# Performance work log

Hardware: AMD Instinct MI355X
Metric: run time of the kernel (lower is better)

Reference implementation:

```python
import math
import jax, jax.numpy as jnp
from jax import lax

D_MODEL = 1024
BATCH = 16
SEQ = 2048
DEPTH = 4
DEC_BATCH = 2
DEC_SEQ = 8192

PLE_DIM = 256
SSD_WIDTH = D_MODEL // 2
SSD_HEAD_DIM = 64
SSD_HEADS = SSD_WIDTH // SSD_HEAD_DIM
SSD_GROUPS = 2
SSD_STATE = 128
SSD_CONV = 3
SSD_CHUNK = 128
S5_WIDTH = D_MODEL // 4
S5_GROUP = 16
S5_GROUPS = S5_WIDTH // S5_GROUP
S5_STATE = 64
SGU_WIDTH = D_MODEL // 4
SGU_HEAD_DIM = 64
SGU_HEADS = SGU_WIDTH // SGU_HEAD_DIM
SGU_CHUNK = 128
D_FF = ((8 * D_MODEL // 3) + 127) // 128 * 128
FFN_CONV = 3
EPS = 1e-6

SSD_XBC = SSD_WIDTH + 2 * SSD_GROUPS * SSD_STATE
O_Z = 0
O_XBC = O_Z + SSD_WIDTH
O_DT = O_XBC + SSD_XBC
O_S5 = O_DT + 2 * SSD_HEADS
O_SGU = O_S5 + S5_WIDTH
IN_WIDTH = O_SGU + 2 * SGU_WIDTH


F32 = jnp.float32


def rmsnorm(x, w):
    xf = x.astype(F32)
    y = xf * lax.rsqrt(jnp.mean(xf * xf, axis=-1, keepdims=True) + EPS) * w.astype(F32)
    return y.astype(x.dtype)


def layernorm(x, w, b):
    xf = x.astype(F32)
    mu = jnp.mean(xf, axis=-1, keepdims=True)
    xc = xf - mu
    var = jnp.mean(xc * xc, axis=-1, keepdims=True)
    return xc * lax.rsqrt(var + 1e-5) * w.astype(F32) + b.astype(F32)


def dwconv_centred(x, w, b):
    k_w = w.shape[0]
    pad = k_w // 2
    seq = x.shape[1]
    xp = jnp.pad(x, ((0, 0), (pad, k_w - 1 - pad), (0, 0)))
    out = b
    for k in range(k_w):
        out = out + xp[:, k:k + seq] * w[k]
    return out


def ssd_scan(x, dt, a, b_in, c_in):
    bsz, seq, n_h, p_dim = x.shape
    n_g, n_s = b_in.shape[2], b_in.shape[3]
    n_r = n_h // n_g
    n_c = seq // SSD_CHUNK
    xr = (x * dt[..., None]).reshape(bsz, n_c, SSD_CHUNK, n_g, n_r, p_dim)
    adt = jnp.moveaxis((dt * a).reshape(bsz, n_c, SSD_CHUNK, n_g, n_r), 2, -1)
    cs = jnp.cumsum(adt, axis=-1)
    br = b_in.reshape(bsz, n_c, SSD_CHUNK, n_g, n_s)
    cr = c_in.reshape(bsz, n_c, SSD_CHUNK, n_g, n_s)
    lower = jnp.tril(jnp.ones((SSD_CHUNK, SSD_CHUNK), dtype=bool))
    diff = cs[..., :, None] - cs[..., None, :]
    lmat = jnp.exp(jnp.where(lower, diff, -jnp.inf))
    cb = jnp.einsum('bclgn,bcsgn->bcgls', cr, br)
    y_diag = jnp.einsum('bcgls,bcgrls,bcsgrp->bclgrp', cb, lmat, xr)
    decay = jnp.exp(cs[..., -1:] - cs)
    states = jnp.einsum('bclgn,bcgrl,bclgrp->bcgrpn', br, decay, xr)
    chunk_decay = jnp.exp(cs[..., -1])

    def step(h, inp):
        s, d = inp
        return h * d[..., None, None] + s, h

    h0 = jnp.zeros((bsz, n_g, n_r, p_dim, n_s), F32)
    _, states_in = lax.scan(step, h0, (jnp.moveaxis(states, 1, 0), jnp.moveaxis(chunk_decay, 1, 0)))
    states_in = jnp.moveaxis(states_in, 0, 1)
    y_off = jnp.einsum('bclgn,bcgrpn,bcgrl->bclgrp', cr, states_in, jnp.exp(cs))
    return (y_diag + y_off).reshape(bsz, seq, n_h, p_dim)


def ssd_mixer(z, xbc, dt_raw, conv_w, conv_b, dt_bias, a_log, d_skip, norm_w):
    bsz, seq, _ = z.shape
    xbc = jax.nn.silu(dwconv_centred(xbc.astype(F32), conv_w.astype(F32), conv_b.astype(F32)))
    gn = SSD_GROUPS * SSD_STATE
    xs = xbc[..., :SSD_WIDTH].reshape(bsz, seq, SSD_HEADS, SSD_HEAD_DIM)
    bs = xbc[..., SSD_WIDTH:SSD_WIDTH + gn].reshape(bsz, seq, SSD_GROUPS, SSD_STATE)
    cs = xbc[..., SSD_WIDTH + gn:].reshape(bsz, seq, SSD_GROUPS, SSD_STATE)
    dt = jax.nn.softplus(dt_raw.astype(F32).reshape(bsz, seq, 2, SSD_HEADS) + dt_bias.astype(F32))
    a = -jnp.exp(a_log.astype(F32))
    flip = lambda t: jnp.flip(t, axis=1)
    y_f = ssd_scan(xs, dt[:, :, 0], a[0], bs, cs)
    y_b = flip(ssd_scan(flip(xs), flip(dt[:, :, 1]), a[1], flip(bs), flip(cs)))
    y = (y_f + y_b + d_skip.astype(F32)[:, None] * xs).reshape(bsz, seq, SSD_WIDTH)
    y = y * jax.nn.silu(z.astype(F32))
    return rmsnorm(y, norm_w)


def complex_linear_combine(e1, e2):
    a1r, a1i, b1r, b1i = e1
    a2r, a2i, b2r, b2i = e2
    return (a2r * a1r - a2i * a1i,
            a2r * a1i + a2i * a1r,
            a2r * b1r - a2i * b1i + b2r,
            a2r * b1i + a2i * b1r + b2i)


def s5_mixer(u, lam_re, lam_im, log_step, b_re, b_im, c_re, c_im, d_skip, glu_w, glu_b):
    bsz, seq, width = u.shape
    uf = u.astype(F32)
    ug = uf.reshape(bsz, seq, S5_GROUPS, S5_GROUP)
    br, bi = b_re.astype(F32), b_im.astype(F32)
    cr, ci = c_re.astype(F32), c_im.astype(F32)
    y = uf * d_skip.astype(F32)
    for k, rev in ((0, False), (1, True)):
        step = jnp.exp(log_step[k].astype(F32))[:, None]
        lr, li = lam_re[k].astype(F32), lam_im[k].astype(F32)
        mag = jnp.exp(lr * step)
        ab_re, ab_im = mag * jnp.cos(li * step), mag * jnp.sin(li * step)
        den = lr * lr + li * li
        f_re = ((ab_re - 1.0) * lr + ab_im * li) / den
        f_im = (ab_im * lr - (ab_re - 1.0) * li) / den
        bb_re = f_re[..., None] * br - f_im[..., None] * bi
        bb_im = f_re[..., None] * bi + f_im[..., None] * br
        bu_re = jnp.einsum('blgi,gpi->blgp', ug, bb_re)
        bu_im = jnp.einsum('blgi,gpi->blgp', ug, bb_im)
        a_re = jnp.broadcast_to(ab_re, bu_re.shape)
        a_im = jnp.broadcast_to(ab_im, bu_im.shape)
        _, _, s_re, s_im = lax.associative_scan(
            complex_linear_combine, (a_re, a_im, bu_re, bu_im), reverse=rev, axis=1)
        y_dir = jnp.einsum('blgp,gip->blgi', s_re, cr) - jnp.einsum('blgp,gip->blgi', s_im, ci)
        y = y + y_dir.reshape(bsz, seq, width)
    y = jax.nn.gelu(y)
    return y * jax.nn.sigmoid(y @ glu_w.astype(F32) + glu_b.astype(F32))


def sgu_mixer(uv, norm_w, norm_b, w_s, b_s):
    bsz, seq, _ = uv.shape
    uv = jax.nn.gelu(uv.astype(F32))
    u, v = uv[..., :SGU_WIDTH], uv[..., SGU_WIDTH:]
    v = layernorm(v, norm_w, norm_b)
    vr = v.reshape(bsz, seq // SGU_CHUNK, SGU_CHUNK, SGU_HEADS, SGU_HEAD_DIM)
    mixed = jnp.einsum('hts,bcshd->bcthd', w_s.astype(F32), vr) + jnp.transpose(b_s.astype(F32))[:, :, None]
    return u * mixed.reshape(bsz, seq, SGU_WIDTH)


def encoder(x, p, norm_mix, w_in, ssd_conv_w, ssd_conv_b, ssd_dt_bias, ssd_a_log, ssd_d, ssd_norm,
            s5_lambda_re, s5_lambda_im, s5_log_step, s5_b_re, s5_b_im, s5_c_re, s5_c_im, s5_d,
            s5_glu_w, s5_glu_b, s5_out_norm, sgu_norm_w, sgu_norm_b, sgu_w, sgu_b, sgu_out_norm,
            w_out, norm_ffn, ffn_w_up, ffn_conv_w, ffn_conv_b, ffn_w_down,
            ple_proj, ple_norm, ple_gate_w, final_norm):
    for i in range(DEPTH):
        h = rmsnorm(x, norm_mix[i])
        proj = h @ w_in[i]
        y_ssd = ssd_mixer(proj[..., O_Z:O_XBC], proj[..., O_XBC:O_DT], proj[..., O_DT:O_S5],
                          ssd_conv_w[i], ssd_conv_b[i], ssd_dt_bias[i], ssd_a_log[i], ssd_d[i], ssd_norm[i])
        y_s5 = rmsnorm(s5_mixer(proj[..., O_S5:O_SGU], s5_lambda_re[i], s5_lambda_im[i], s5_log_step[i],
                                s5_b_re[i], s5_b_im[i], s5_c_re[i], s5_c_im[i], s5_d[i],
                                s5_glu_w[i], s5_glu_b[i]), s5_out_norm[i])
        y_sgu = rmsnorm(sgu_mixer(proj[..., O_SGU:], sgu_norm_w[i], sgu_norm_b[i], sgu_w[i], sgu_b[i]),
                        sgu_out_norm[i])
        mix = jnp.concatenate([y_ssd, y_s5, y_sgu], axis=-1).astype(x.dtype)
        x = x + mix @ w_out[i]
        h = rmsnorm(x, norm_ffn[i])
        up = dwconv_centred(h @ ffn_w_up[i], ffn_conv_w[i], ffn_conv_b[i])
        gate, val = up[..., :D_FF], up[..., D_FF:]
        x = x + (jax.nn.silu(gate) * val) @ ffn_w_down[i]
        e = p[i] @ ple_proj[i]
        g = jax.nn.sigmoid(rmsnorm(x, ple_norm[i]) @ ple_gate_w[i])
        x = x + g * e
    return rmsnorm(x, final_norm)


def setup_inputs(seed: int = 0) -> dict:
    key = jax.random.key(seed)
    keys = jax.random.split(key, 64)
    counter = [0]

    def nk():
        counter[0] += 1
        return keys[counter[0] - 1]

    def nrm(shape, scale):
        return scale * jax.random.normal(nk(), shape, F32)

    def gain(shape):
        return 1.0 + nrm(shape, 0.02)

    def log_uniform(shape, lo, hi):
        return jax.random.uniform(nk(), shape, F32, minval=math.log(lo), maxval=math.log(hi))

    L = DEPTH
    ssd_dt = jnp.exp(log_uniform((L, 2, SSD_HEADS), 1e-3, 1e-1))
    lam_im = jnp.broadcast_to(math.pi * jnp.arange(S5_STATE, dtype=F32), (L, 2, S5_GROUPS, S5_STATE))
    return {
        "x_prompt": nrm((BATCH, SEQ, D_MODEL), 1.0),
        "x_sample": nrm((DEC_BATCH, DEC_SEQ, D_MODEL), 1.0),
        "p_prompt": nrm((DEPTH, BATCH, SEQ, PLE_DIM), 1.0),
        "p_sample": nrm((DEPTH, DEC_BATCH, DEC_SEQ, PLE_DIM), 1.0),
        "norm_mix": gain((L, D_MODEL)),
        "w_in": nrm((L, D_MODEL, IN_WIDTH), D_MODEL ** -0.5),
        "ssd_conv_w": nrm((L, SSD_CONV, SSD_XBC), SSD_CONV ** -0.5),
        "ssd_conv_b": nrm((L, SSD_XBC), 0.01),
        "ssd_dt_bias": ssd_dt + jnp.log(-jnp.expm1(-ssd_dt)),
        "ssd_a_log": jnp.log(jax.random.uniform(nk(), (L, 2, SSD_HEADS), F32, minval=1.0, maxval=16.0)),
        "ssd_d": gain((L, SSD_HEADS)),
        "ssd_norm": gain((L, SSD_WIDTH)),
        "s5_lambda_re": -0.5 + nrm((L, 2, S5_GROUPS, S5_STATE), 0.01),
        "s5_lambda_im": lam_im,
        "s5_log_step": log_uniform((L, 2, S5_GROUPS), 1e-3, 1e-1),
        "s5_b_re": nrm((L, S5_GROUPS, S5_STATE, S5_GROUP), (2 * S5_GROUP) ** -0.5),
        "s5_b_im": nrm((L, S5_GROUPS, S5_STATE, S5_GROUP), (2 * S5_GROUP) ** -0.5),
        "s5_c_re": nrm((L, S5_GROUPS, S5_GROUP, S5_STATE), S5_STATE ** -0.5),
        "s5_c_im": nrm((L, S5_GROUPS, S5_GROUP, S5_STATE), S5_STATE ** -0.5),
        "s5_d": nrm((L, S5_WIDTH), 1.0),
        "s5_glu_w": nrm((L, S5_WIDTH, S5_WIDTH), S5_WIDTH ** -0.5),
        "s5_glu_b": nrm((L, S5_WIDTH), 0.01),
        "s5_out_norm": gain((L, S5_WIDTH)),
        "sgu_norm_w": gain((L, SGU_WIDTH)),
        "sgu_norm_b": nrm((L, SGU_WIDTH), 0.01),
        "sgu_w": nrm((L, SGU_HEADS, SGU_CHUNK, SGU_CHUNK), SGU_CHUNK ** -0.5),
        "sgu_b": gain((L, SGU_HEADS, SGU_CHUNK)),
        "sgu_out_norm": gain((L, SGU_WIDTH)),
        "w_out": nrm((L, D_MODEL, D_MODEL), D_MODEL ** -0.5),
        "norm_ffn": gain((L, D_MODEL)),
# ... rest of the reference not shown
```

## Files before the change

kernel.hip:

```cpp
#include <hip/hip_runtime.h>
#include <hip/hip_cooperative_groups.h>
#include <cstdio>
#include <cstdint>
namespace cg = cooperative_groups;
#ifndef SINGLE_LAUNCH
#define SINGLE_LAUNCH 1
#endif
namespace pg8 {
#define PG8_LAS __attribute__((address_space(3)))
typedef unsigned short bf16_t;
typedef short bf16x8 __attribute__((ext_vector_type(8)));
typedef float f32x4 __attribute__((ext_vector_type(4)));
typedef unsigned u32x4 __attribute__((ext_vector_type(4)));
constexpr int BM = 256, BK = 64, HALF = 128, HTB = HALF * BK * 2  , STAGE_BYTES = 8 * HTB, NXCD = 8, WGM = 8;

__host__ __device__ __forceinline__ int lds_byte(int r, int c) { const int st = (r >> 4) * 2 + (c >> 5), rr = r & 15, cc = c & 31, ob = rr * 64 + cc * 2; return st * 1024 + (ob ^ (((ob >> 9) & 1) << 5)); }
__host__ __device__ __forceinline__ void stage_rc(int b, int& R, int& C) { const int st = b / 1024, sb = b % 1024, swz = sb ^ (((sb >> 9) & 1) << 5); R = (st >> 1) * 16 + swz / 64; C = (st & 1) * 32 + (swz % 64) / 2; }
__host__ __device__ __forceinline__ int perm32(int rho) { const int n = rho >> 4, i = rho & 15; return 8 * (i >> 2) + 4 * n + (i & 3); }

struct Unit { int pm, pn; };
struct Gemm { const bf16_t* A; const bf16_t* Bt; int M, N, K; };

struct StaticOrder {
    int nM, nN, nwg, G, c;
// ... 152 lines not shown
constexpr size_t W_WOUT = W_WIN + (size_t)INP * 1024 * 2;
constexpr size_t W_WUP = W_WOUT + (size_t)1024 * 1024 * 2;
constexpr size_t W_WDOWN = W_WUP + (size_t)UPW * 1024 * 2;
constexpr size_t W_WP = W_WDOWN + (size_t)1024 * DFF * 2;
constexpr size_t W_WG = W_WP + (size_t)1024 * 256 * 2;
constexpr size_t W_GLU = W_WG + (size_t)1024 * 1024 * 2;
constexpr size_t W_SGU = W_GLU + (size_t)256 * 256 * 2;
constexpr size_t W_PBF = W_SGU + (size_t)4 * 128 * 128 * 2;
constexpr size_t W_DT = W_PBF + (size_t)M_TOK * 256 * 2;
constexpr size_t W_PARTA = W_DT + (size_t)M_TOK * 16 * 4;
constexpr size_t W_PARTB = W_PARTA + (size_t)M_TOK * 16 * 4;
constexpr size_t W_SSQ = W_PARTB + (size_t)M_TOK * 16 * 4;
constexpr size_t W_DECAY = W_SSQ + (size_t)M_TOK * 2 * 4;
constexpr size_t W_HLOC = W_DECAY + (size_t)NCHUNK * 16 * 4;
constexpr size_t W_HIN = W_HLOC + (size_t)NCHUNK * 2 * 16 * 64 * 8;
constexpr size_t W_AB = W_HIN + (size_t)NCHUNK * 2 * 16 * 64 * 8;
constexpr size_t W_ABL = W_AB + (size_t)2 * 16 * 64 * 8;
constexpr size_t W_BOP = W_ABL + (size_t)2 * 16 * 64 * 8;
constexpr size_t W_COP = W_BOP + (size_t)2 * 16 * 128 * 16 * 2;
constexpr size_t W_EDGE = W_COP + (size_t)16 * 16 * 128 * 2;
constexpr size_t W_BAR = W_EDGE + (size_t)(M_TOK / 256) * 4 * 2 * DFF * 2;
constexpr size_t W2_BASE = W_BAR + 16384;
constexpr size_t WS_TOTAL = W2_BASE + (W_PBF - W_WIN) + (W_EDGE - W_AB);
__host__ __device__ __forceinline__ size_t woff(size_t off, int layer) { return !(layer & 1) ? off : (off < W_PBF ? W2_BASE + (off - W_WIN) : W2_BASE + (W_PBF - W_WIN) + (off - W_AB)); }

struct Params {
    const float* in[38];
    float* out; unsigned char* ws;
    int ph_lo, ph_hi;
};
typedef const __attribute__((address_space(4))) unsigned char* kaptr_t;
struct Ctx {
    kaptr_t ka; int rep;
    __device__ __forceinline__ const float* in(int i) const { return *(const float* const __attribute__((address_space(4)))*)(ka + 8 * i); }
    __device__ __forceinline__ float* out() const { return *(float* const __attribute__((address_space(4)))*)(ka + 8 * 38); }
    __device__ __forceinline__ unsigned char* ws() const { return *(unsigned char* const __attribute__((address_space(4)))*)(ka + 8 * 39); }
};
enum { I_XP = 0, I_XS, I_PP, I_PS, I_NORM_MIX, I_W_IN, I_SSD_CW, I_SSD_CB, I_SSD_DTB, I_SSD_ALOG, I_SSD_D, I_SSD_NORM, I_S5_LRE, I_S5_LIM, I_S5_LSTEP,
       I_S5_BRE, I_S5_BIM, I_S5_CRE, I_S5_CIM, I_S5_D, I_S5_GLUW, I_S5_GLUB, I_S5_ONORM, I_SGU_NW, I_SGU_NB, I_SGU_W, I_SGU_B, I_SGU_ONORM, I_W_OUT, I_NORM_FFN,
       I_FFN_UP, I_FFN_CW, I_FFN_CB, I_FFN_DOWN, I_PLE_PROJ, I_PLE_NORM, I_PLE_GATE, I_FINAL_NORM };

__device__ __forceinline__ int ltid() { int t = threadIdx.x; asm volatile("" : "+v"(t)); return t; }
__device__ __forceinline__ float bflo(unsigned w) { return __uint_as_float(w << 16); }
__device__ __forceinline__ float bfhi(unsigned w) { return __uint_as_float(w & 0xffff0000u); }
__device__ __forceinline__ float bf2f(bf16_t b) { return __uint_as_float(((unsigned)b) << 16); }
typedef __bf16 nbf16x2 __attribute__((ext_vector_type(2)));
__device__ __forceinline__ unsigned pk2(float lo, float hi) { f32x2v v; v.x = lo; v.y = hi; const nbf16x2 b = __builtin_convertvector(v, nbf16x2); return __builtin_bit_cast(unsigned, b); }
__device__ __forceinline__ bf16_t f2bf(float f) { return (bf16_t)(pk2(f, 0.f) & 0xffffu); }
__device__ __forceinline__ void unpack8(const u32x4 r, float (&v)[8]) { v[0] = bflo(r.x); v[1] = bfhi(r.x); v[2] = bflo(r.y); v[3] = bfhi(r.y); v[4] = bflo(r.z); v[5] = bfhi(r.z); v[6] = bflo(r.w); v[7] = bfhi(r.w); }
__device__ __forceinline__ u32x4 pack8(const float (&v)[8]) { u32x4 o; o.x = pk2(v[0], v[1]); o.y = pk2(v[2], v[3]); o.z = pk2(v[4], v[5]); o.w = pk2(v[6], v[7]); return o; }
__device__ __forceinline__ float sigmoidf_(float x) { return __builtin_amdgcn_rcpf(1.0f + __builtin_amdgcn_exp2f(x * -1.4426950408889634f)); }
__device__ __forceinline__ float siluf_(float x) { return x * sigmoidf_(x); }
__device__ __forceinline__ float geluf_(float x) { const float u = 0.7978845608f * (x + 0.044715f * x * x * x); return x * sigmoidf_(2.0f * u); }
__device__ __forceinline__ float softplusf_(float x) { return x > 20.f ? x : log1pf(__expf(x)); }
__device__ __forceinline__ bool tok_first(int t) { return t < MP ? ((t & 2047) == 0) : (((t - MP) & 8191) == 0); }
__device__ __forceinline__ bool tok_last(int t) { return t < MP ? ((t & 2047) == 2047) : (((t - MP) & 8191) == 8191); }
__device__ __forceinline__ float wave_incl_scan(float v, int lane) {
#pragma unroll
    for (int o = 1; o < 64; o <<= 1) { const float t = __shfl_up(v, o); if (lane >= o) v += t; }
    return v;
}
__device__ __forceinline__ float row_rstd16(const float* part, int row) {
    const f32x4* p = (const f32x4*)(part + (size_t)row * 16);
    const f32x4 a = p[0], b = p[1], c = p[2], d = p[3];
    const float s = (((a[0] + a[1]) + (a[2] + a[3])) + ((b[0] + b[1]) + (b[2] + b[3]))) + (((c[0] + c[1]) + (c[2] + c[3])) + ((d[0] + d[1]) + (d[2] + d[3])));
    return rsqrtf(s * (1.0f / 1024.0f) + 1e-6f);
}
struct RowRs { float s0, s1; };
__device__ __forceinline__ RowRs rowrs_load(const float* part, int rowbase  , int lane) {
    RowRs r; const int rr = rowbase + (lane >> 4) * 16 + (lane & 15); r.s0 = row_rstd16(part, rr); r.s1 = row_rstd16(part, rr + 128); return r;
}
__device__ __forceinline__ float rowrs_get(const RowRs& r, int ai, int m, int fr) { return __shfl(ai ? r.s1 : r.s0, m * 16 + fr); }
__device__ __forceinline__ int prow(int j, int i) { return 32 * (j >> 1) + 8 * (i >> 2) + 4 * (j & 1) + (i & 3); }
#define MFMA32(a, b, c) __builtin_amdgcn_mfma_f32_16x16x32_bf16((a), (b), (c), 0, 0, 0)
#define MFMA16(a, b, c) __builtin_amdgcn_mfma_f32_16x16x16bf16_1k((a), (b), (c), 0, 0, 0)
#define WAVE_LDS_FENCE() do { asm volatile("s_waitcnt lgkmcnt(0)" ::: "memory"); __builtin_amdgcn_wave_barrier(); } while (0)

#ifndef GEMM_ALIGN_EPI
#define GEMM_ALIGN_EPI true
#endif
#ifndef GEMM_SP2
#define GEMM_SP2 true
#endif
struct EpiProj {
    static constexpr bool PERM = true, AFTER_DRAIN = false;
    bf16_t* proj; float* dt; const float* part;
    __device__ __forceinline__ void operator()(const f32x4 (&acc)[2][2][4][2], const Unit& u, int wr, int wc, int fr, int fq) const {
        const int row0 = u.pm * 256 + wr * 64 + fr, colb = u.pn * 256 + wc * 32 + 8 * fq;
        const RowRs rr = rowrs_load(part, u.pm * 256 + wr * 64, fq * 16 + fr);
#pragma unroll
        for (int ai = 0; ai < 2; ++ai)
#pragma unroll
            for (int m = 0; m < 4; ++m) {
                const int row = row0 + ai * 128 + m * 16; const float rs = rowrs_get(rr, ai, m, fr);
#pragma unroll
                for (int bj = 0; bj < 2; ++bj) {
                    const int col = colb + bj * 128; const f32x4 v0 = acc[ai][bj][m][0] * rs, v1 = acc[ai][bj][m][1] * rs;
                    if (col < INW) { u32x4 w; w.x = pk2(v0[0], v0[1]); w.y = pk2(v0[2], v0[3]); w.z = pk2(v1[0], v1[1]); w.w = pk2(v1[2], v1[3]); *(u32x4*)(proj + (size_t)row * INW + col) = w; }
                    if (col >= O_DT && col < O_DT + 16) { float* d = dt + (size_t)row * 16 + (col - O_DT); *(f32x4*)d = v0; *(f32x4*)(d + 4) = v1; }
                }
            }
    }
};
template <bool SCALE> struct EpiBf16S {
    static constexpr bool PERM = true, AFTER_DRAIN = false;
    bf16_t* O; int ldc; const float* part;
    __device__ __forceinline__ void operator()(const f32x4 (&acc)[2][2][4][2], const Unit& u, int wr, int wc, int fr, int fq) const {
        const int row0 = u.pm * 256 + wr * 64 + fr, colb = u.pn * 256 + wc * 32 + 8 * fq;
        RowRs rr; rr.s0 = 1.f; rr.s1 = 1.f; if (SCALE) rr = rowrs_load(part, u.pm * 256 + wr * 64, fq * 16 + fr);
#pragma unroll
        for (int ai = 0; ai < 2; ++ai)
#pragma unroll
            for (int m = 0; m < 4; ++m) {
                const int row = row0 + ai * 128 + m * 16; float rs = 1.0f; if (SCALE) rs = rowrs_get(rr, ai, m, fr);
#pragma unroll
                for (int bj = 0; bj < 2; ++bj) {
                    const int col = colb + bj * 128; const f32x4 v0 = acc[ai][bj][m][0] * rs, v1 = acc[ai][bj][m][1] * rs;
                    u32x4 w; w.x = pk2(v0[0], v0[1]); w.y = pk2(v0[2], v0[3]); w.z = pk2(v1[0], v1[1]); w.w = pk2(v1[2], v1[3]); *(u32x4*)(O + (size_t)row * ldc + col) = w;
                }
            }
    }
};
template <bool GATE> struct EpiResid {
    static constexpr bool PERM = true, AFTER_DRAIN = false;
    const bf16_t* xin; bf16_t* xout; float* part_out; const float* part_in; const bf16_t* e; int rep;
    __device__ __forceinline__ void operator()(const f32x4 (&acc)[2][2][4][2], const Unit& u, int wr, int wc, int fr, int fq) const {
// ... 158 lines not shown
    }
    {
        f32x2v* ab = (f32x2v*)(ws + woff(W_AB, layer)); f32x2v* abL = (f32x2v*)(ws + woff(W_ABL, layer)); bf16_t* bop = (bf16_t*)(ws + woff(W_BOP, layer)); bf16_t* cop = (bf16_t*)(ws + woff(W_COP, layer));
        for (int it = blockIdx.x; it < 32; it += gridDim.x) { const int k = it >> 4, g = it & 15, p = tid & 63, q = tid >> 6;
            const float step = expf(P.in(I_S5_LSTEP)[(layer * 2 + k) * 16 + g]);
            const float lr = P.in(I_S5_LRE)[((size_t)(layer * 2 + k) * 16 + g) * 64 + p], li = P.in(I_S5_LIM)[((size_t)(layer * 2 + k) * 16 + g) * 64 + p];
            const float mag = expf(lr * step); const float rev = li * step * 0.15915494309189535f; const float fr1 = rev - floorf(rev);
            const float abr = mag * __builtin_amdgcn_cosf(fr1), abi = mag * __builtin_amdgcn_sinf(fr1);
            const float den = lr * lr + li * li; const float f_re = ((abr - 1.0f) * lr + abi * li) / den, f_im = (abi * lr - (abr - 1.0f) * li) / den;
            if (q == 0) { f32x2v t; t.x = abr; t.y = abi; ab[(k * 16 + g) * 64 + p] = t;
                const float magL = expf(lr * step * 128.0f); const float revL = rev * 128.0f; const float frL = revL - floorf(revL);
                f32x2v tl; tl.x = magL * __builtin_amdgcn_cosf(frL); tl.y = magL * __builtin_amdgcn_sinf(frL); abL[(k * 16 + g) * 64 + p] = tl; }
#pragma unroll
            for (int cc = 0; cc < 2; ++cc) { const int c = 2 * q + cc;
                const float br = P.in(I_S5_BRE)[(((size_t)layer * 16 + g) * 64 + p) * 16 + c], bi = P.in(I_S5_BIM)[(((size_t)layer * 16 + g) * 64 + p) * 16 + c];
                bop[((size_t)(k * 16 + g) * 128 + p) * 16 + c] = f2bf(f_re * br - f_im * bi);
                bop[((size_t)(k * 16 + g) * 128 + 64 + p) * 16 + c] = f2bf(f_re * bi + f_im * br); }
            if (k == 0) {
#pragma unroll
                for (int j = 0; j < 4; ++j) { const int e = tid * 4 + j, i = e >> 7, kk = e & 127;
                    const float v = kk < 64 ? P.in(I_S5_CRE)[(((size_t)layer * 16 + g) * 16 + i) * 64 + kk] : -P.in(I_S5_CIM)[(((size_t)layer * 16 + g) * 16 + i) * 64 + (kk - 64)];
                    cop[((size_t)g * 16 + i) * 128 + kk] = f2bf(v); }
            }
        }
    }
}
__device__ __forceinline__ void pconv_phase(const Ctx& P, int layer) {
    unsigned char* ws = P.ws(); const int tid = ltid(); const size_t gtid = (size_t)blockIdx.x * 512 + tid, gthreads = (size_t)gridDim.x * 512;
    {
        bf16_t* dst = (bf16_t*)(ws + W_PBF);
        for (size_t i = gtid; i < (size_t)M_TOK * 32; i += gthreads) { const int row = (int)(i >> 5), cgi = (int)(i & 31);
            const float* src = row < MP ? P.in(I_PP) + ((size_t)layer * MP + row) * 256 : P.in(I_PS) + ((size_t)layer * (M_TOK - MP) + (row - MP)) * 256;
            const f32x4 a = *(const f32x4*)(src + cgi * 8), b = *(const f32x4*)(src + cgi * 8 + 4);
            u32x4 o; o.x = pk2(a[0], a[1]); o.y = pk2(a[2], a[3]); o.z = pk2(b[0], b[1]); o.w = pk2(b[2], b[3]); *(u32x4*)(dst + (size_t)row * 256 + cgi * 8) = o; }
    }
}
__device__ __forceinline__ void xinit_phase(const Ctx& P) {
    unsigned char* ws = P.ws(); const int tid = ltid(), lane = tid & 63, wave = tid >> 6;
    {
        bf16_t* xb = (bf16_t*)P.out(); float* part = (float*)(ws + W_PARTA);
        for (int row = blockIdx.x * 8 + wave; row < M_TOK; row += gridDim.x * 8) {
            const float* src = row < MP ? P.in(I_XP) + (size_t)row * 1024 : P.in(I_XS) + (size_t)(row - MP) * 1024;
            float ss = 0.f;
#pragma unroll
            for (int j = 0; j < 4; ++j) { const f32x4 v = ((const f32x4*)src)[lane + 64 * j];
                u32x2 w; w.x = pk2(v[0], v[1]); w.y = pk2(v[2], v[3]); ((u32x2*)(xb + (size_t)row * 1024))[lane + 64 * j] = w;
                ss += (v[0] * v[0] + v[1] * v[1]) + (v[2] * v[2] + v[3] * v[3]); }
            ss += __shfl_xor(ss, 1); ss += __shfl_xor(ss, 2);
            if ((lane & 3) == 0) part[(size_t)row * 16 + (lane >> 2)] = ss;
        }
    }
}

template <bool TR, int LG> __device__ __forceinline__ void conv_silu_tile(const bf16_t* proj, int t0, bool hp, bool hn, int cc0, const float* cw, const float* cb, bf16_t* dst) {
    constexpr int NG = 1 << LG;
    constexpr int NQ = TR ? (NG / 8) : 1, NL = TR ? 2 : 4;
    const int tid = ltid();
    u32x4 rc[2][NL], rp[2][NL], rn[2][NL];
#define CST_LOAD(q_, s_) do { const int cc_ = cc0 + (TR ? ((tid >> 6) + 8 * (q_)) : (tid & 15)) * 8; \
        _Pragma("unroll") for (int i_ = 0; i_ < NL; ++i_) { const int l_ = TR ? ((tid & 63) + 64 * i_) : ((tid >> 4) + 32 * i_); const bf16_t* base_ = proj + (size_t)(t0 + l_) * INW + O_XBC + cc_; \
            const bool vp_ = (l_ > 0) | hp, vn_ = (l_ < 127) | hn; const u32x4 zz_ = {0u, 0u, 0u, 0u}; \
            rc[s_][i_] = *(const u32x4*)base_; const u32x4 tp_ = *(const u32x4*)(base_ - (vp_ ? INW : 0)), tn_ = *(const u32x4*)(base_ + (vn_ ? INW : 0)); rp[s_][i_] = vp_ ? tp_ : zz_; rn[s_][i_] = vn_ ? tn_ : zz_; } } while (0)
    CST_LOAD(0, 0);
#pragma unroll
    for (int q = 0; q < NQ; ++q) {
        const int cgi = TR ? ((tid >> 6) + 8 * q) : (tid & 15);
        const int cc = cc0 + cgi * 8;
        float w0[8], w1[8], w2[8], bb[8];
#pragma unroll
        for (int hlf = 0; hlf < 2; ++hlf) { const f32x4 a = *(const f32x4*)(cw + cc + 4 * hlf), b = *(const f32x4*)(cw + 1024 + cc + 4 * hlf), c = *(const f32x4*)(cw + 2048 + cc + 4 * hlf), d = *(const f32x4*)(cb + cc + 4 * hlf);
#pragma unroll
            for (int j = 0; j < 4; ++j) { w0[4 * hlf + j] = a[j]; w1[4 * hlf + j] = b[j]; w2[4 * hlf + j] = c[j]; bb[4 * hlf + j] = d[j]; } }
        if (q + 1 < NQ) CST_LOAD(q + 1, (q + 1) & 1);
#pragma unroll
        for (int i = 0; i < NL; ++i) {
            const int l = TR ? ((tid & 63) + 64 * i) : ((tid >> 4) + 32 * i);
            float xp[8], xc[8], xn[8], o[8];
            unpack8(rp[q & 1][i], xp); unpack8(rc[q & 1][i], xc); unpack8(rn[q & 1][i], xn);
#pragma unroll
            for (int j = 0; j < 8; ++j) o[j] = siluf_(bb[j] + w0[j] * xp[j] + w1[j] * xc[j] + w2[j] * xn[j]);
            if (TR) {
#pragma unroll
                for (int j = 0; j < 8; ++j) dst[(cgi * 8 + j) * 136 + l] = f2bf(o[j]);
            } else { *(u32x4*)(dst + l * 136 + cgi * 8) = pack8(o); }
        }
        if (q + 1 < NQ) asm volatile("" ::: "memory");
    }
#undef CST_LOAD
}

struct XhRegs { u32x4 rc[2], rp[2], rn[2]; };
__device__ __forceinline__ void xh_load(XhRegs& R, const bf16_t* proj, int t0, bool hp, bool hn, int cc0, int tid) {
    const int cc = cc0 + (tid >> 6) * 8;
#pragma unroll
    for (int i = 0; i < 2; ++i) { const int l = (tid & 63) + 64 * i; const bf16_t* base = proj + (size_t)(t0 + l) * INW + O_XBC + cc;
        const bool vp = (l > 0) | hp, vn = (l < 127) | hn; const u32x4 zz = {0u, 0u, 0u, 0u};
        R.rc[i] = *(const u32x4*)base; const u32x4 tp = *(const u32x4*)(base - (vp ? INW : 0)), tn = *(const u32x4*)(base + (vn ? INW : 0)); R.rp[i] = vp ? tp : zz; R.rn[i] = vn ? tn : zz; }
}
__device__ __forceinline__ void xh_store(const XhRegs& R, int cc0, const float* cw, const float* cb, bf16_t* dst, int tid) {
    const int cgi = tid >> 6, cc = cc0 + cgi * 8;
    float w0[8], w1[8], w2[8], bb[8];
#pragma unroll
    for (int hlf = 0; hlf < 2; ++hlf) { const f32x4 a = *(const f32x4*)(cw + cc + 4 * hlf), b = *(const f32x4*)(cw + 1024 + cc + 4 * hlf), c = *(const f32x4*)(cw + 2048 + cc + 4 * hlf), d = *(const f32x4*)(cb + cc + 4 * hlf);
#pragma unroll
        for (int j = 0; j < 4; ++j) { w0[4 * hlf + j] = a[j]; w1[4 * hlf + j] = b[j]; w2[4 * hlf + j] = c[j]; bb[4 * hlf + j] = d[j]; } }
#pragma unroll
    for (int i = 0; i < 2; ++i) { const int l = (tid & 63) + 64 * i; float xp[8], xc[8], xn[8];
        unpack8(R.rp[i], xp); unpack8(R.rc[i], xc); unpack8(R.rn[i], xn);
#pragma unroll
        for (int j = 0; j < 8; ++j) dst[(cgi * 8 + j) * 136 + l] = f2bf(siluf_(bb[j] + w0[j] * xp[j] + w1[j] * xc[j] + w2[j] * xn[j])); }
}

__device__ __forceinline__ void ssd_s1_item(const Ctx& P, int layer, int item, unsigned char* shm) {
    int tid_ = ltid(); const int tid = tid_, lane = tid & 63, wave = tid >> 6, fr = lane & 15, fq = lane >> 4;
    const int chunk = item >> 1, g = item & 1, t0 = chunk * 128;
    const bool hp = !tok_first(t0), hn = !tok_last(t0 + 127);
    unsigned char* ws = P.ws(); const bf16_t* proj = (const bf16_t*)(ws + R_PROJ); const float* dtb = (const float*)(ws + W_DT);
    bf16_t* Bt = (bf16_t*)shm; bf16_t* xT = (bf16_t*)(shm + 34816); float* WGT = (float*)(shm + 104448);
    const float* cw = P.in(I_SSD_CW) + (size_t)layer * 3 * 1024; const float* cb = P.in(I_SSD_CB) + (size_t)layer * 1024;
    conv_silu_tile<true, 4>(proj, t0, hp, hn, 512 + g * 128, cw, cb, Bt);
    conv_silu_tile<true, 5>(proj, t0, hp, hn, g * 256, cw, cb, xT);
    const int hh = wave & 3, dir = wave >> 2, h = g * 4 + hh;
    {
        const float bias = P.in(I_SSD_DTB)[(layer * 2 + dir) * 8 + h], a = -expf(P.in(I_SSD_ALOG)[(layer * 2 + dir) * 8 + h]);
        const int l0 = 2 * lane;
        const float d0 = softplusf_(dtb[(size_t)(t0 + l0) * 16 + dir * 8 + h] + bias), d1 = softplusf_(dtb[(size_t)(t0 + l0 + 1) * 16 + dir * 8 + h] + bias);
        const float a0 = d0 * a, a1 = d1 * a;
        const float incl = wave_incl_scan(a0 + a1, lane); const float total = __shfl(incl, 63);
        const float cs1 = incl, cs0 = incl - a1;
        float w0, w1;
        if (dir == 0) { w0 = d0 * __expf(total - cs0); w1 = d1 * __expf(total - cs1); }
        else { w0 = d0 * __expf(cs0 - a0); w1 = d1 * __expf(cs0); }
        WGT[wave * 128 + l0] = w0; WGT[wave * 128 + l0 + 1] = w1;
        if (lane == 0) ((float*)(ws + W_DECAY))[(chunk * 2 + dir) * 8 + h] = __expf(total);
    }
    __syncthreads();
    f32x4 acc[4][8];
#pragma unroll
    for (int i = 0; i < 4; ++i)
#pragma unroll
        for (int j = 0; j < 8; ++j) acc[i][j] = (f32x4){0.f, 0.f, 0.f, 0.f};
#pragma unroll
    for (int ks = 0; ks < 4; ++ks) {
        const f32x4 wa = *(const f32x4*)(WGT + wave * 128 + ks * 32 + fq * 8), wb = *(const f32x4*)(WGT + wave * 128 + ks * 32 + fq * 8 + 4);
        bf16x8 af[4];
#pragma unroll
        for (int i = 0; i < 4; ++i) { const u32x4 r = *(const u32x4*)(xT + (hh * 64 + 16 * i + fr) * 136 + ks * 32 + fq * 8);
            u32x4 s; s.x = pk2(bflo(r.x) * wa[0], bfhi(r.x) * wa[1]); s.y = pk2(bflo(r.y) * wa[2], bfhi(r.y) * wa[3]); s.z = pk2(bflo(r.z) * wb[0], bfhi(r.z) * wb[1]); s.w = pk2(bflo(r.w) * wb[2], bfhi(r.w) * wb[3]);
            af[i] = __builtin_bit_cast(bf16x8, s); }
#pragma unroll
        for (int j = 0; j < 8; ++j) { const bf16x8 bfj = *(const bf16x8*)(Bt + prow(j, fr) * 136 + ks * 32 + fq * 8);
#pragma unroll
            for (int i = 0; i < 4; ++i) acc[i][j] = MFMA32(bfj, af[i], acc[i][j]); }
    }
    bf16_t* st = (bf16_t*)(ws + R_STATES) + ((size_t)(chunk * 2 + dir) * 8 + h) * 8192;
#pragma unroll
    for (int i = 0; i < 4; ++i)
#pragma unroll
        for (int jj = 0; jj < 4; ++jj) { u32x4 w; w.x = pk2(acc[i][2 * jj][0], acc[i][2 * jj][1]); w.y = pk2(acc[i][2 * jj][2], acc[i][2 * jj][3]); w.z = pk2(acc[i][2 * jj + 1][0], acc[i][2 * jj + 1][1]); w.w = pk2(acc[i][2 * jj + 1][2], acc[i][2 * jj + 1][3]);
            *(u32x4*)(st + (16 * i + fr) * 128 + 32 * jj + 8 * fq) = w; }
    __syncthreads();
}

__device__ __forceinline__ void ssd_scan_item(const Ctx& P, int item) {
    int tid_ = ltid(); const int tid = tid_; unsigned char* ws = P.ws();
    const int sp = item >> 5, rem = item & 31; const int seq = sp < 2 ? 16 + sp : sp - 2; const int dir = rem >> 4, h = (rem >> 1) & 7, ps = rem & 1;
    const int nC = seq < 16 ? 16 : 64, cbase = seq < 16 ? seq * 16 : 256 + (seq - 16) * 64;
    const int p = ps * 32 + (tid >> 4), ng = tid & 15;
    bf16_t* states = (bf16_t*)(ws + R_STATES); const float* decay = (const float*)(ws + W_DECAY);
    float run[8];
#pragma unroll
    for (int j = 0; j < 8; ++j) run[j] = 0.f;
    {
        long sstride = dir == 0 ? (long)(2 * 8 * 8192) : -(long)(2 * 8 * 8192);
        int dstride = dir == 0 ? 16 : -16;
        asm volatile("" : "+v"(sstride), "+v"(dstride));
        const int cfirst = cbase + (dir == 0 ? 0 : nC - 1);
        bf16_t* a0 = states + ((size_t)(cfirst * 2 + dir) * 8 + h) * 8192 + p * 128 + ng * 8;
        const float* d0 = decay + (cfirst * 2 + dir) * 8 + h;
        for (int c8 = 0; c8 < nC; c8 += 8) {
            u32x4 v[8]; float dc[8];
#pragma unroll
            for (int i = 0; i < 8; ++i) { v[i] = *(const u32x4*)(a0 + i * sstride); dc[i] = d0[i * dstride]; }
#pragma unroll
            for (int i = 0; i < 8; ++i) { float sv[8]; unpack8(v[i], sv); if (P.rep == 0) *(u32x4*)(a0 + i * sstride) = pack8(run);
#pragma unroll
                for (int j = 0; j < 8; ++j) run[j] = run[j] * dc[i] + sv[j]; }
            a0 += 8 * sstride; d0 += 8 * dstride;
        }
    }
}

#define S3_PRELOAD(hq) do { xh_load(XR, proj, t0, hp, hn, g * 256 + (hq) * 64, tid); \
        const bf16_t* sf_ = states + ((size_t)(chunk * 2 + 0) * 8 + g * 4 + (hq)) * 8192; const bf16_t* sb_ = states + ((size_t)(chunk * 2 + 1) * 8 + g * 4 + (hq)) * 8192; \
        _Pragma("unroll") for (int i_ = 0; i_ < 2; ++i_) { const int it_ = tid + 512 * i_, p_ = it_ >> 4, c_ = it_ & 15; hfr[i_] = *(const u32x4*)(sf_ + p_ * 128 + c_ * 8); hbr[i_] = *(const u32x4*)(sb_ + p_ * 128 + c_ * 8); } } while (0)
__device__ __forceinline__ void ssd_s3_item(const Ctx& P, int layer, int item, unsigned char* shm) {
    int tid_ = ltid(); const int tid = tid_, lane = tid & 63, wave = tid >> 6, fr = lane & 15, fq = lane >> 4;
    const int chunk = item >> 1, g = item & 1, t0 = chunk * 128;
    const bool hp = !tok_first(t0), hn = !tok_last(t0 + 127);
    unsigned char* ws = P.ws(); const bf16_t* proj = (const bf16_t*)(ws + R_PROJ); const float* dtb = (const float*)(ws + W_DT);
    bf16_t* Cn = (bf16_t*)shm; bf16_t* BW = (bf16_t*)(shm + 34816); bf16_t* xTh = (bf16_t*)(shm + 69632); bf16_t* Hf = (bf16_t*)(shm + 87040); bf16_t* Hb = (bf16_t*)(shm + 104448);
    float* CSF = (float*)(shm + 121856); float* RCS = (float*)(shm + 123904); float* DTF = (float*)(shm + 125952); float* DTB = (float*)(shm + 128000);
    const float* cw = P.in(I_SSD_CW) + (size_t)layer * 3 * 1024; const float* cb = P.in(I_SSD_CB) + (size_t)layer * 1024;
    const bf16_t* states = (const bf16_t*)(ws + R_STATES);
// ... 76 lines not shown
template <bool FULL> __device__ __forceinline__ void s5_item(const Ctx& P, int layer, int item, unsigned char* shm) {
    int tid_ = ltid(); const int tid = tid_, lane = tid & 63, wave = tid >> 6, fr = lane & 15, fq = lane >> 4;
    const int sq = item >> 2, k = (item >> 1) & 1, g = (item & 1) * 8 + wave;
    unsigned char* ws = P.ws(); const bf16_t* proj = (const bf16_t*)(ws + R_PROJ);
    const f32x2v* ab = (const f32x2v*)(ws + woff(W_AB, layer)); const bf16_t* bop = (const bf16_t*)(ws + woff(W_BOP, layer)); const bf16_t* cop = (const bf16_t*)(ws + woff(W_COP, layer));
    bf16_t* S = (bf16_t*)(shm + wave * 4352);
    float are[4], aim[4], sre[4], sim[4]; bf16x4 bre[4], bim[4]; bf16x8 cf[4];
    const int seg = sq * 4 + fq;
#pragma unroll
    for (int j = 0; j < 4; ++j) { const f32x2v t = ab[(k * 16 + g) * 64 + 16 * j + fr]; are[j] = t.x; aim[j] = t.y;
        bre[j] = *(const bf16x4*)(bop + ((size_t)(k * 16 + g) * 128 + 16 * j + fr) * 16 + fq * 4);
        bim[j] = *(const bf16x4*)(bop + ((size_t)(k * 16 + g) * 128 + 64 + 16 * j + fr) * 16 + fq * 4);
        if (FULL) { cf[j] = *(const bf16x8*)(cop + ((size_t)g * 16 + fr) * 128 + j * 32 + fq * 8);
            const f32x2v hi = ((const f32x2v*)(ws + W_HIN))[((size_t)(seg * 2 + k) * 16 + g) * 64 + 16 * j + fr]; sre[j] = hi.x; sim[j] = hi.y; }
        else { sre[j] = 0.f; sim[j] = 0.f; } }
    const int qa = fr >> 2, ra = fr & 3;
    const bf16_t* abase = proj + O_S5 + g * 16 + fq * 4;
    const int tokA0 = (sq * 4 + qa) * 128;
    bf16_t* yb = (bf16_t*)(ws + R_S5Y) + (size_t)k * M_TOK * 256 + g * 16 + fr;
    bf16x4 afr = *(const bf16x4*)(abase + (size_t)(tokA0 + (k == 0 ? ra : 127 - ra)) * INW);
    for (int tb = 0; tb < 32; ++tb) {
        const bf16x4 acur = afr;
        if (tb < 31) { const int tau = (tb + 1) * 4 + ra; afr = *(const bf16x4*)(abase + (size_t)(tokA0 + (k == 0 ? tau : 127 - tau)) * INW); }
        f32x4 ure[4], uim[4];
#pragma unroll
        for (int j = 0; j < 4; ++j) { ure[j] = MFMA16(acur, bre[j], ((f32x4){0.f, 0.f, 0.f, 0.f})); uim[j] = MFMA16(acur, bim[j], ((f32x4){0.f, 0.f, 0.f, 0.f})); }
#pragma unroll
        for (int r = 0; r < 4; ++r)
#pragma unroll
            for (int j = 0; j < 4; ++j) { const float nre = are[j] * sre[j] - aim[j] * sim[j] + ure[j][r], nim = are[j] * sim[j] + aim[j] * sre[j] + uim[j][r]; sre[j] = nre; sim[j] = nim;
                if (FULL) { S[(4 * fq + r) * 136 + 16 * j + fr] = f2bf(nre); S[(4 * fq + r) * 136 + 64 + 16 * j + fr] = f2bf(nim); } }
        if (FULL) {
            WAVE_LDS_FENCE();
            f32x4 ya = (f32x4){0.f, 0.f, 0.f, 0.f};
#pragma unroll
            for (int ks = 0; ks < 4; ++ks) { const bf16x8 a2 = *(const bf16x8*)(S + fr * 136 + ks * 32 + fq * 8); ya = MFMA32(a2, cf[ks], ya); }
            WAVE_LDS_FENCE();
#pragma unroll
            for (int r = 0; r < 4; ++r) { const int tau = tb * 4 + r; const int tok = seg * 128 + (k == 0 ? tau : 127 - tau); yb[(size_t)tok * 256] = f2bf(ya[r]); }
        }
    }
    if (!FULL) {
        f32x2v* hl = (f32x2v*)(ws + W_HLOC);
#pragma unroll
        for (int j = 0; j < 4; ++j) { f32x2v t; t.x = sre[j]; t.y = sim[j]; hl[((size_t)(seg * 2 + k) * 16 + g) * 64 + 16 * j + fr] = t; }
    }
}
__device__ __forceinline__ void s5_carry(const Ctx& P, int layer) {
    unsigned char* ws = P.ws(); const f32x2v* abL = (const f32x2v*)(ws + woff(W_ABL, layer)); const f32x2v* hl = (const f32x2v*)(ws + W_HLOC); f32x2v* hin = (f32x2v*)(ws + W_HIN);
    for (int idx = blockIdx.x * 512 + ltid(); idx < 18 * 2048; idx += gridDim.x * 512) {
        const int p = idx & 63, g = (idx >> 6) & 15, k = (idx >> 10) & 1, seq = idx >> 11;
        const int nS = seq < 16 ? 16 : 64, sbase = seq < 16 ? seq * 16 : 256 + (seq - 16) * 64;
        const f32x2v a = abL[(k * 16 + g) * 64 + p]; float rr = 0.f, ri = 0.f;
        for (int s8 = 0; s8 < nS; s8 += 8) {
            f32x2v v[8]; size_t o[8];
#pragma unroll
            for (int i = 0; i < 8; ++i) { const int sg = sbase + (k == 0 ? s8 + i : nS - 1 - (s8 + i)); o[i] = ((size_t)(sg * 2 + k) * 16 + g) * 64 + p; v[i] = hl[o[i]]; }
#pragma unroll
            for (int i = 0; i < 8; ++i) { f32x2v t; t.x = rr; t.y = ri; hin[o[i]] = t;
                const float nr = a.x * rr - a.y * ri + v[i].x, ni = a.x * ri + a.y * rr + v[i].y; rr = nr; ri = ni; }
        }
    }
}

__device__ __forceinline__ void sgu_item(const Ctx& P, int layer, int chunk, unsigned char* shm) {
    int tid_ = ltid(); const int tid = tid_, lane = tid & 63, wave = tid >> 6, fr = lane & 15, fq = lane >> 4, t0 = chunk * 128;
    unsigned char* ws = P.ws(); const bf16_t* proj = (const bf16_t*)(ws + R_PROJ); bf16_t* vT = (bf16_t*)shm;
    {
        const int l = tid >> 2, part = tid & 3; const bf16_t* src = proj + (size_t)(t0 + l) * INW + O_SGU + 256 + part * 64;
        float v[64]; float s = 0.f;
#pragma unroll
        for (int i = 0; i < 8; ++i) { float t[8]; unpack8(*(const u32x4*)(src + i * 8), t);
#pragma unroll
            for (int j = 0; j < 8; ++j) { v[i * 8 + j] = geluf_(t[j]); s += v[i * 8 + j]; } }
        s += __shfl_xor(s, 1); s += __shfl_xor(s, 2); const float mean = s * (1.0f / 256.0f); float q = 0.f;
#pragma unroll
        for (int i = 0; i < 64; ++i) { v[i] -= mean; q += v[i] * v[i]; }
        q += __shfl_xor(q, 1); q += __shfl_xor(q, 2); const float rstd = rsqrtf(q * (1.0f / 256.0f) + 1e-5f);
        const float* nw = P.in(I_SGU_NW) + layer * 256 + part * 64; const float* nb = P.in(I_SGU_NB) + layer * 256 + part * 64;
#pragma unroll
        for (int i = 0; i < 64; ++i) vT[(part * 64 + i) * 136 + l] = f2bf(v[i] * rstd * nw[i] + nb[i]);
    }
    __syncthreads();
    const int t = 16 * wave + fr; const bf16_t* Wsg = (const bf16_t*)(ws + woff(W_SGU, layer));
    f32x4 acc[4][4];
#pragma unroll
    for (int h = 0; h < 4; ++h)
#pragma unroll
        for (int j = 0; j < 4; ++j) acc[h][j] = (f32x4){0.f, 0.f, 0.f, 0.f};
#pragma unroll
    for (int h = 0; h < 4; ++h)
#pragma unroll
        for (int ks = 0; ks < 4; ++ks) { const bf16x8 sec = *(const bf16x8*)(Wsg + ((size_t)h * 128 + t) * 128 + ks * 32 + fq * 8);
#pragma unroll
            for (int j = 0; j < 4; ++j) { const bf16x8 fst = *(const bf16x8*)(vT + (h * 64 + 16 * j + fr) * 136 + ks * 32 + fq * 8); acc[h][j] = MFMA32(fst, sec, acc[h][j]); } }
    float ss = 0.f;
#pragma unroll
    for (int h = 0; h < 4; ++h) { const float bs = P.in(I_SGU_B)[(layer * 4 + h) * 128 + t];
#pragma unroll
        for (int j = 0; j < 4; ++j) { const int ch = h * 64 + 16 * j + 4 * fq; const u32x2 uw = *(const u32x2*)(proj + (size_t)(t0 + t) * INW + O_SGU + ch);
            const float u0 = geluf_(bflo(uw.x)), u1 = geluf_(bfhi(uw.x)), u2 = geluf_(bflo(uw.y)), u3 = geluf_(bfhi(uw.y));
            f32x4 o; o[0] = u0 * (acc[h][j][0] + bs); o[1] = u1 * (acc[h][j][1] + bs); o[2] = u2 * (acc[h][j][2] + bs); o[3] = u3 * (acc[h][j][3] + bs);
            acc[h][j] = o; ss += (o[0] * o[0] + o[1] * o[1]) + (o[2] * o[2] + o[3] * o[3]); } }
    ss += __shfl_xor(ss, 16); ss += __shfl_xor(ss, 32);
    const float rstd = rsqrtf(ss * (1.0f / 256.0f) + 1e-6f); bf16_t* mix = (bf16_t*)(ws + R_MIX); const float* onw = P.in(I_SGU_ONORM) + layer * 256;
#pragma unroll
    for (int h = 0; h < 4; ++h)
#pragma unroll
        for (int j = 0; j < 4; ++j) { const int ch = h * 64 + 16 * j + 4 * fq; const f32x4 w4 = *(const f32x4*)(onw + ch); const f32x4 o = acc[h][j];
            u32x2 w; w.x = pk2(o[0] * rstd * w4[0], o[1] * rstd * w4[1]); w.y = pk2(o[2] * rstd * w4[2], o[3] * rstd * w4[3]); *(u32x2*)(mix + (size_t)(t0 + t) * 1024 + 768 + ch) = w; }
    __syncthreads();
}

__device__ __forceinline__ void finalize_item(const Ctx& P, int layer, int tile, unsigned char* shm) {
// ... 243 lines not shown
```

Baseline: 8.399 ms.

## Store SSD conv tiles row-major and read transposed via ds_read_tr16

The SSD chunk item now writes the conv+SiLU outputs for B and x in natural row-major LDS layout with padded strides, instead of scattering transposed 16-bit stores. It reads the MFMA operands with the transposed LDS read instruction. The aim is to remove the slow element-wise transposed LDS writes. The change also swaps log1pf for the fast __logf in softplus and simplifies the S5 carry loop to a non-batched load. That removes memory-level parallelism there, and the ks loop is no longer unrolled.

```diff
diff --git a/kernel.hip b/kernel.hip
--- a/kernel.hip
+++ b/kernel.hip
@@ -228,7 +228,7 @@
 __device__ __forceinline__ float sigmoidf_(float x) { return __builtin_amdgcn_rcpf(1.0f + __builtin_amdgcn_exp2f(x * -1.4426950408889634f)); }
 __device__ __forceinline__ float siluf_(float x) { return x * sigmoidf_(x); }
 __device__ __forceinline__ float geluf_(float x) { const float u = 0.7978845608f * (x + 0.044715f * x * x * x); return x * sigmoidf_(2.0f * u); }
-__device__ __forceinline__ float softplusf_(float x) { return x > 20.f ? x : log1pf(__expf(x)); }
+__device__ __forceinline__ float softplusf_(float x) { return x > 20.f ? x : __logf(1.0f + __expf(x)); }
 __device__ __forceinline__ bool tok_first(int t) { return t < MP ? ((t & 2047) == 0) : (((t - MP) & 8191) == 0); }
 __device__ __forceinline__ bool tok_last(int t) { return t < MP ? ((t & 2047) == 2047) : (((t - MP) & 8191) == 8191); }
 __device__ __forceinline__ float wave_incl_scan(float v, int lane) {
@@ -248,6 +248,8 @@
 }
 __device__ __forceinline__ float rowrs_get(const RowRs& r, int ai, int m, int fr) { return __shfl(ai ? r.s1 : r.s0, m * 16 + fr); }
 __device__ __forceinline__ int prow(int j, int i) { return 32 * (j >> 1) + 8 * (i >> 2) + 4 * (j & 1) + (i & 3); }
+typedef short s16x4 __attribute__((ext_vector_type(4)));
+__device__ __forceinline__ s16x4 lds_tr4(const bf16_t* p) { return __builtin_amdgcn_ds_read_tr16_b64_v4i16((__attribute__((address_space(3))) s16x4*)p); }
 #define MFMA32(a, b, c) __builtin_amdgcn_mfma_f32_16x16x32_bf16((a), (b), (c), 0, 0, 0)
 #define MFMA16(a, b, c) __builtin_amdgcn_mfma_f32_16x16x16bf16_1k((a), (b), (c), 0, 0, 0)
 #define WAVE_LDS_FENCE() do { asm volatile("s_waitcnt lgkmcnt(0)" ::: "memory"); __builtin_amdgcn_wave_barrier(); } while (0)
@@ -512,7 +514,7 @@
     }
 }
 
-template <bool TR, int LG> __device__ __forceinline__ void conv_silu_tile(const bf16_t* proj, int t0, bool hp, bool hn, int cc0, const float* cw, const float* cb, bf16_t* dst) {
+template <bool TR, int LG, int LD = 136> __device__ __forceinline__ void conv_silu_tile(const bf16_t* proj, int t0, bool hp, bool hn, int cc0, const float* cw, const float* cb, bf16_t* dst) {
     constexpr int NG = 1 << LG;
     constexpr int NQ = TR ? (NG / 8) : 1, NL = TR ? 2 : 4;
     const int tid = ltid();
@@ -542,7 +544,7 @@
             if (TR) {
 #pragma unroll
                 for (int j = 0; j < 8; ++j) dst[(cgi * 8 + j) * 136 + l] = f2bf(o[j]);
-            } else { *(u32x4*)(dst + l * 136 + cgi * 8) = pack8(o); }
+            } else { *(u32x4*)(dst + l * LD + cgi * 8) = pack8(o); }
         }
         if (q + 1 < NQ) asm volatile("" ::: "memory");
     }
@@ -576,10 +578,11 @@
     const int chunk = item >> 1, g = item & 1, t0 = chunk * 128;
     const bool hp = !tok_first(t0), hn = !tok_last(t0 + 127);
     unsigned char* ws = P.ws(); const bf16_t* proj = (const bf16_t*)(ws + R_PROJ); const float* dtb = (const float*)(ws + W_DT);
-    bf16_t* Bt = (bf16_t*)shm; bf16_t* xT = (bf16_t*)(shm + 34816); float* WGT = (float*)(shm + 104448);
+    bf16_t* Bn = (bf16_t*)shm; bf16_t* Xn = (bf16_t*)(shm + 34816); float* WGT = (float*)(shm + 104448);
     const float* cw = P.in(I_SSD_CW) + (size_t)layer * 3 * 1024; const float* cb = P.in(I_SSD_CB) + (size_t)layer * 1024;
-    conv_silu_tile<true, 4>(proj, t0, hp, hn, 512 + g * 128, cw, cb, Bt);
-    conv_silu_tile<true, 5>(proj, t0, hp, hn, g * 256, cw, cb, xT);
+    conv_silu_tile<false, 4, 136>(proj, t0, hp, hn, 512 + g * 128, cw, cb, Bn); asm volatile("" ::: "memory");
+    conv_silu_tile<false, 4, 264>(proj, t0, hp, hn, g * 256, cw, cb, Xn); asm volatile("" ::: "memory");
+    conv_silu_tile<false, 4, 264>(proj, t0, hp, hn, g * 256 + 128, cw, cb, Xn + 128); asm volatile("" ::: "memory");
     const int hh = wave & 3, dir = wave >> 2, h = g * 4 + hh;
     {
         const float bias = P.in(I_SSD_DTB)[(layer * 2 + dir) * 8 + h], a = -expf(P.in(I_SSD_ALOG)[(layer * 2 + dir) * 8 + h]);
@@ -600,16 +603,21 @@
     for (int i = 0; i < 4; ++i)
 #pragma unroll
         for (int j = 0; j < 8; ++j) acc[i][j] = (f32x4){0.f, 0.f, 0.f, 0.f};
-#pragma unroll
+#pragma unroll 1
     for (int ks = 0; ks < 4; ++ks) {
         const f32x4 wa = *(const f32x4*)(WGT + wave * 128 + ks * 32 + fq * 8), wb = *(const f32x4*)(WGT + wave * 128 + ks * 32 + fq * 8 + 4);
         bf16x8 af[4];
-#pragma unroll
-        for (int i = 0; i < 4; ++i) { const u32x4 r = *(const u32x4*)(xT + (hh * 64 + 16 * i + fr) * 136 + ks * 32 + fq * 8);
-            u32x4 s; s.x = pk2(bflo(r.x) * wa[0], bfhi(r.x) * wa[1]); s.y = pk2(bflo(r.y) * wa[2], bfhi(r.y) * wa[3]); s.z = pk2(bflo(r.z) * wb[0], bfhi(r.z) * wb[1]); s.w = pk2(bflo(r.w) * wb[2], bfhi(r.w) * wb[3]);
+        const int krow = ks * 32 + 8 * fq + (fr >> 2);
+#pragma unroll
+        for (int i = 0; i < 4; ++i) { const bf16_t* ap = Xn + krow * 264 + hh * 64 + 16 * i + 4 * (fr & 3);
+            const s16x4 r0 = lds_tr4(ap), r1 = lds_tr4(ap + 4 * 264);
+            u32x4 s; s.x = pk2(bf2f((bf16_t)r0[0]) * wa[0], bf2f((bf16_t)r0[1]) * wa[1]); s.y = pk2(bf2f((bf16_t)r0[2]) * wa[2], bf2f((bf16_t)r0[3]) * wa[3]);
+            s.z = pk2(bf2f((bf16_t)r1[0]) * wb[0], bf2f((bf16_t)r1[1]) * wb[1]); s.w = pk2(bf2f((bf16_t)r1[2]) * wb[2], bf2f((bf16_t)r1[3]) * wb[3]);
             af[i] = __builtin_bit_cast(bf16x8, s); }
 #pragma unroll
-        for (int j = 0; j < 8; ++j) { const bf16x8 bfj = *(const bf16x8*)(Bt + prow(j, fr) * 136 + ks * 32 + fq * 8);
+        for (int j = 0; j < 8; ++j) { const bf16_t* bp = Bn + krow * 136 + 32 * (j >> 1) + 8 * (fr & 3) + 4 * (j & 1);
+            const s16x4 b0 = lds_tr4(bp), b1 = lds_tr4(bp + 4 * 136);
+            bf16x8 bfj; bfj[0] = b0[0]; bfj[1] = b0[1]; bfj[2] = b0[2]; bfj[3] = b0[3]; bfj[4] = b1[0]; bfj[5] = b1[1]; bfj[6] = b1[2]; bfj[7] = b1[3];
 #pragma unroll
             for (int i = 0; i < 4; ++i) acc[i][j] = MFMA32(bfj, af[i], acc[i][j]); }
     }
@@ -792,14 +800,9 @@
         const int p = idx & 63, g = (idx >> 6) & 15, k = (idx >> 10) & 1, seq = idx >> 11;
         const int nS = seq < 16 ? 16 : 64, sbase = seq < 16 ? seq * 16 : 256 + (seq - 16) * 64;
         const f32x2v a = abL[(k * 16 + g) * 64 + p]; float rr = 0.f, ri = 0.f;
-        for (int s8 = 0; s8 < nS; s8 += 8) {
-            f32x2v v[8]; size_t o[8];
-#pragma unroll
-            for (int i = 0; i < 8; ++i) { const int sg = sbase + (k == 0 ? s8 + i : nS - 1 - (s8 + i)); o[i] = ((size_t)(sg * 2 + k) * 16 + g) * 64 + p; v[i] = hl[o[i]]; }
-#pragma unroll
-            for (int i = 0; i < 8; ++i) { f32x2v t; t.x = rr; t.y = ri; hin[o[i]] = t;
-                const float nr = a.x * rr - a.y * ri + v[i].x, ni = a.x * ri + a.y * rr + v[i].y; rr = nr; ri = ni; }
-        }
+        for (int s = 0; s < nS; ++s) { const int sg = sbase + (k == 0 ? s : nS - 1 - s); const size_t o = ((size_t)(sg * 2 + k) * 16 + g) * 64 + p;
+            const f32x2v v = hl[o]; f32x2v t; t.x = rr; t.y = ri; hin[o] = t;
+            const float nr = a.x * rr - a.y * ri + v.x, ni = a.x * ri + a.y * rr + v.y; rr = nr; ri = ni; }
     }
 }
 
```

Measured after the change: 8.345 ms. No clear change (-0.6%).
